# Performance work log

Measured on AMD Instinct MI355X. Metric: run time of the kernel, lower is better.

Reference implementation:

```python
"""Hybrid autoregressive decoder trunk: 4 layers of a macaron hybrid block.

Even layers: token mixing by two parallel head groups sharing ONE combined input
projection and ONE output projection:
  A) multi-head latent attention (low-rank q / kv compression, decoupled rotary key),
  B) chunked causal spatial-gating MLP (gMLP SGU over 128-position chunks).
Odd layers: short gated depthwise convolution mixer (LFM2 style).
Every layer: x += 0.5*FFN_pre(norm x); x += Mixer(norm x); x += 0.5*FFN_post(norm x).
Final RMSNorm.

Inputs:  x (BATCH, SEQ, D_MODEL) float32, positions (BATCH, SEQ) int32, weights.
Output:  (BATCH, SEQ, D_MODEL).
"""
import jax, jax.numpy as jnp
from jax import lax

D_MODEL = 1024
BATCH = 1
SEQ = 16384
DEPTH = 4

MLA_HEADS = 8
QK_NOPE_DIM = 64
QK_ROPE_DIM = 32
V_HEAD_DIM = 64
Q_LORA_RANK = 384
KV_LORA_RANK = 256
ROPE_THETA = 10000.0
Q_BLOCK = 128
SG_GROUPS = 8
SG_GROUP_DIM = 64
SG_WIDTH = SG_GROUPS * SG_GROUP_DIM
SG_CHUNK = 128
CONV_WIDTH = D_MODEL
CONV_K = 3
D_FF = 2816
NORM_EPS = 1e-6

MLA_OUT = MLA_HEADS * V_HEAD_DIM
MIX_WIDTH = MLA_OUT + SG_WIDTH
QK_HEAD_DIM = QK_NOPE_DIM + QK_ROPE_DIM
EVEN_IN = Q_LORA_RANK + KV_LORA_RANK + QK_ROPE_DIM + 2 * SG_WIDTH
N_EVEN = (DEPTH + 1) // 2
N_ODD = DEPTH // 2


def rms_norm(x, g):
    x32 = x.astype(jnp.float32)
    y = x32 * lax.rsqrt(jnp.mean(x32 * x32, axis=-1, keepdims=True) + NORM_EPS)
    return (y * g.astype(jnp.float32)).astype(x.dtype)


def swiglu(h, w_gate, w_up, w_down):
    return (jax.nn.silu(h @ w_gate) * (h @ w_up)) @ w_down


def rope_tables(positions):
    inv_freq = ROPE_THETA ** (-jnp.arange(0, QK_ROPE_DIM, 2, dtype=jnp.float32) / QK_ROPE_DIM)
    ang = positions.astype(jnp.float32)[..., None] * inv_freq
    return jnp.cos(ang), jnp.sin(ang)


def apply_rope(t, cos, sin):
    t32 = t.astype(jnp.float32)
    t1, t2 = jnp.split(t32, 2, axis=-1)
    out = jnp.concatenate([t1 * cos - t2 * sin, t1 * sin + t2 * cos], axis=-1)
    return out.astype(t.dtype)


def mla_attention(q_nope, q_rope, k_nope, k_rope, v):
    B, S, H, _ = q_nope.shape
    nb = S // Q_BLOCK
    scale = QK_HEAD_DIM ** -0.5
    k_idx = jnp.arange(S)

    def to_blocks(t):
        return jnp.moveaxis(t.reshape(B, nb, Q_BLOCK, *t.shape[2:]), 1, 0)

    def one_block(args):
        qn, qr, i = args
        s = (jnp.einsum('bqhd,bkhd->bhqk', qn, k_nope, preferred_element_type=jnp.float32)
             + jnp.einsum('bqhr,bkr->bhqk', qr, k_rope, preferred_element_type=jnp.float32)) * scale
        q_idx = i * Q_BLOCK + jnp.arange(Q_BLOCK)
        s = jnp.where(k_idx[None, :] <= q_idx[:, None], s, -jnp.inf)
        p = jax.nn.softmax(s, axis=-1).astype(v.dtype)
        return jnp.einsum('bhqk,bkhd->bqhd', p, v)

    out = lax.map(one_block, (to_blocks(q_nope), to_blocks(q_rope), jnp.arange(nb)))
    return jnp.moveaxis(out, 0, 1).reshape(B, S, H * V_HEAD_DIM)


def spatial_gating(z, sg_norm, sg_w, sg_b):
    u, v = jnp.split(z, 2, axis=-1)
    v = rms_norm(v, sg_norm)
    B, S, _ = v.shape
    nc = S // SG_CHUNK
    v = v.reshape(B, nc, SG_CHUNK, SG_GROUPS, SG_GROUP_DIM)
    w = sg_w * jnp.tril(jnp.ones((SG_CHUNK, SG_CHUNK), dtype=sg_w.dtype))
    mixed = jnp.einsum('gts,bnsgc->bntgc', w, v) + sg_b.T[None, None, :, :, None]
    return u * mixed.reshape(B, S, SG_WIDTH)


def mla_sgu_mixer(h, cos, sin, w_in, q_norm, w_uq, kv_norm, w_ukv, sg_norm, sg_w, sg_b, w_out):
    B, S, _ = h.shape
    proj = h @ w_in
    c_q, c_kv, k_rope, z = jnp.split(
        proj, [Q_LORA_RANK, Q_LORA_RANK + KV_LORA_RANK, Q_LORA_RANK + KV_LORA_RANK + QK_ROPE_DIM], axis=-1)
    q = (rms_norm(c_q, q_norm) @ w_uq).reshape(B, S, MLA_HEADS, QK_HEAD_DIM)
    q_nope = q[..., :QK_NOPE_DIM]
    q_rope = apply_rope(q[..., QK_NOPE_DIM:], cos[:, :, None, :], sin[:, :, None, :])
    k_rope = apply_rope(k_rope, cos, sin)
    kv = (rms_norm(c_kv, kv_norm) @ w_ukv).reshape(B, S, MLA_HEADS, QK_NOPE_DIM + V_HEAD_DIM)
    k_nope, v = kv[..., :QK_NOPE_DIM], kv[..., QK_NOPE_DIM:]
    attn = mla_attention(q_nope, q_rope, k_nope, k_rope, v)
    sg = spatial_gating(jax.nn.gelu(z, approximate=False), sg_norm, sg_w, sg_b)
    return jnp.concatenate([attn, sg], axis=-1) @ w_out


def short_conv_mixer(h, w_in, conv_w, w_out):
    b_gate, c_gate, z = jnp.split(h @ w_in, 3, axis=-1)
    y = lax.conv_general_dilated(
        c_gate * z, conv_w[:, None, :], window_strides=(1,), padding=[(CONV_K - 1, 0)],
        dimension_numbers=('NWC', 'WIO', 'NWC'), feature_group_count=CONV_WIDTH)
    return (b_gate * y) @ w_out


def setup_inputs(seed: int = 0) -> dict:
    key = jax.random.key(seed)
    keys = iter(jax.random.split(key, 32))
    f32 = jnp.float32

    def dense(shape, fan_in):
        return jax.random.normal(next(keys), shape, f32) * (fan_in ** -0.5)

    def gain(shape):
        return 1.0 + 0.1 * jax.random.normal(next(keys), shape, f32)

    x = jax.random.normal(next(keys), (BATCH, SEQ, D_MODEL), f32)
    offset = jax.random.randint(next(keys), (BATCH, 1), 0, 1024, dtype=jnp.int32)
    positions = offset + jnp.arange(SEQ, dtype=jnp.int32)[None, :]
    return {
        "x": x,
        "positions": positions,
        "ffn_pre_norm": gain((DEPTH, D_MODEL)),
        "ffn_pre_w_gate": dense((DEPTH, D_MODEL, D_FF), D_MODEL),
        "ffn_pre_w_up": dense((DEPTH, D_MODEL, D_FF), D_MODEL),
        "ffn_pre_w_down": dense((DEPTH, D_FF, D_MODEL), D_FF),
        "mix_norm": gain((DEPTH, D_MODEL)),
        "ffn_post_norm": gain((DEPTH, D_MODEL)),
        "ffn_post_w_gate": dense((DEPTH, D_MODEL, D_FF), D_MODEL),
        "ffn_post_w_up": dense((DEPTH, D_MODEL, D_FF), D_MODEL),
        "ffn_post_w_down": dense((DEPTH, D_FF, D_MODEL), D_FF),
        "even_w_in": dense((N_EVEN, D_MODEL, EVEN_IN), D_MODEL),
        "q_norm": gain((N_EVEN, Q_LORA_RANK)),
        "w_uq": dense((N_EVEN, Q_LORA_RANK, MLA_HEADS * QK_HEAD_DIM), Q_LORA_RANK),
        "kv_norm": gain((N_EVEN, KV_LORA_RANK)),
        "w_ukv": dense((N_EVEN, KV_LORA_RANK, MLA_HEADS * (QK_NOPE_DIM + V_HEAD_DIM)), KV_LORA_RANK),
        "sg_norm": gain((N_EVEN, SG_WIDTH)),
        "sg_w": dense((N_EVEN, SG_GROUPS, SG_CHUNK, SG_CHUNK), SG_CHUNK),
        "sg_b": gain((N_EVEN, SG_GROUPS, SG_CHUNK)),
        "even_w_out": dense((N_EVEN, MIX_WIDTH, D_MODEL), MIX_WIDTH),
        "conv_w_in": dense((N_ODD, D_MODEL, 3 * CONV_WIDTH), D_MODEL),
        "conv_w": dense((N_ODD, CONV_K, CONV_WIDTH), CONV_K),
        "conv_w_out": dense((N_ODD, CONV_WIDTH, D_MODEL), CONV_WIDTH),
        "final_norm": gain((D_MODEL,)),
    }


def reference(x, positions, ffn_pre_norm, ffn_pre_w_gate, ffn_pre_w_up, ffn_pre_w_down,
              mix_norm, ffn_post_norm, ffn_post_w_gate, ffn_post_w_up, ffn_post_w_down,
              even_w_in, q_norm, w_uq, kv_norm, w_ukv, sg_norm, sg_w, sg_b, even_w_out,
              conv_w_in, conv_w, conv_w_out, final_norm):
    cos, sin = rope_tables(positions)
    for layer in range(DEPTH):
        x = x + 0.5 * swiglu(rms_norm(x, ffn_pre_norm[layer]),
                             ffn_pre_w_gate[layer], ffn_pre_w_up[layer], ffn_pre_w_down[layer])
        h = rms_norm(x, mix_norm[layer])
        if layer % 2 == 0:
            e = layer // 2
            x = x + mla_sgu_mixer(h, cos, sin, even_w_in[e], q_norm[e], w_uq[e], kv_norm[e],
                                  w_ukv[e], sg_norm[e], sg_w[e], sg_b[e], even_w_out[e])
        else:
            o = layer // 2
            x = x + short_conv_mixer(h, conv_w_in[o], conv_w[o], conv_w_out[o])
        x = x + 0.5 * swiglu(rms_norm(x, ffn_post_norm[layer]),
                             ffn_post_w_gate[layer], ffn_post_w_up[layer], ffn_post_w_down[layer])
    return rms_norm(x, final_norm)
```

## Files before the change

### kernel.hip

```cpp
#include <hip/hip_runtime.h>
#include <hip/hip_cooperative_groups.h>
#include <cstdio>
#include <cstdint>
#include <cmath>
namespace cg = cooperative_groups;
namespace pg8 {
#define PG8_LAS __attribute__((address_space(3)))
typedef unsigned short bf16_t;
typedef short bf16x8 __attribute__((ext_vector_type(8)));
typedef float f32x4 __attribute__((ext_vector_type(4)));
typedef unsigned u32x4 __attribute__((ext_vector_type(4)));
constexpr int BM = 256, BK = 64, HALF = 128, HTB = HALF * BK * 2  , STAGE_BYTES = 8 * HTB, NXCD = 8, WGM = 8;

__host__ __device__ __forceinline__ int lds_byte(int r, int c) { const int st = (r >> 4) * 2 + (c >> 5), rr = r & 15, cc = c & 31, ob = rr * 64 + cc * 2; return st * 1024 + (ob ^ (((ob >> 9) & 1) << 5)); }
__host__ __device__ __forceinline__ void stage_rc(int b, int& R, int& C) { const int st = b / 1024, sb = b % 1024, swz = sb ^ (((sb >> 9) & 1) << 5); R = (st >> 1) * 16 + swz / 64; C = (st & 1) * 32 + (swz % 64) / 2; }
__host__ __device__ __forceinline__ int perm32(int rho) { const int n = rho >> 4, i = rho & 15; return 8 * (i >> 2) + 4 * n + (i & 3); }

struct Unit { int pm, pn; };
struct Gemm { const bf16_t* A; const bf16_t* Bt; int M, N, K, lda, ldb; };

struct StaticOrder {
    int nM, nN, nwg, G, c;
    __host__ __device__ void init(int M, int N, int G_, int c_) { nM = M / BM; nN = N / BM; nwg = nM * nN; G = G_; c = c_; }
    __host__ __device__ bool next(int i, Unit& u) const {
// ... 212 lines not shown
typedef float f32x2 __attribute__((ext_vector_type(2)));
typedef float f32x16 __attribute__((ext_vector_type(16)));
typedef unsigned u32x4 __attribute__((ext_vector_type(4)));
typedef unsigned u32x2 __attribute__((ext_vector_type(2)));

constexpr int S = 16384, DM = 1024, FF = 2816, NGU = 2 * FF;
constexpr int PW = 1792;
constexpr int P_CQ = 0, P_CKV = 384, P_KR = 640, P_U = 768, P_V = 1280;
constexpr int QW = 768;
constexpr float EPS = 1e-6f;
constexpr int NTHREADS = 512, NWAVES = 8;
constexpr int LDS_BYTES = 147456;
constexpr int LDS_MISC = 131072;

constexpr size_t MiB = (size_t)1 << 20;
constexpr size_t OFF_SS = 342 * MiB;
constexpr size_t OFF_ROPE = 2 * MiB;
constexpr size_t OFF_WGU = 4 * MiB;
constexpr size_t OFF_WD = 92 * MiB;
constexpr size_t OFF_WIN = 136 * MiB;
constexpr size_t OFF_WUQ = 143 * MiB;
constexpr size_t OFF_WUKV = 145 * MiB;
constexpr size_t OFF_WOUT = 146 * MiB;
constexpr size_t OFF_WCIN = 150 * MiB;
constexpr size_t OFF_WCOUT = 162 * MiB;
constexpr size_t OFF_XB = 166 * MiB;
constexpr size_t OFF_ACT = 198 * MiB;
constexpr size_t OFF_P = OFF_ACT, OFF_Q = OFF_ACT + 56 * MiB, OFF_KN = OFF_ACT + 80 * MiB, OFF_V = OFF_ACT + 96 * MiB, OFF_MIX = OFF_ACT + 112 * MiB;
constexpr size_t OFF_CZ = OFF_ACT, OFF_BG = OFF_ACT + 32 * MiB, OFF_G = OFF_ACT + 64 * MiB;
constexpr size_t OFF_BAR = 361 * MiB;
constexpr size_t WS_END = 362 * MiB;

struct Params {
    const float* in[24];
    float* out;
    unsigned char* ws;
    float inv_freq[16];
    int step_lo, step_hi;
};

__device__ __forceinline__ float bf2f(unsigned short b) { return __uint_as_float((unsigned)b << 16); }
__device__ __forceinline__ unsigned pk_bf16(float lo, float hi) { return pg8::cvt_pk_bf16(lo, hi); }
__device__ __forceinline__ int crow(int r, int h) { return (r & 3) + 8 * (r >> 2) + 4 * h; }
__device__ __forceinline__ float swap32_max(float v) {
    auto rr = __builtin_amdgcn_permlane32_swap(__float_as_uint(v), __float_as_uint(v), false, false);
    return fmaxf(__uint_as_float(rr[0]), __uint_as_float(rr[1]));
}
__device__ __forceinline__ float swap32_sum(float v) {
    auto rr = __builtin_amdgcn_permlane32_swap(__float_as_uint(v), __float_as_uint(v), false, false);
    return __uint_as_float(rr[0]) + __uint_as_float(rr[1]);
}

__device__ __forceinline__ float row_ss(const float* st, int row, int nsl) {
    const f32x4* q = (const f32x4*)(st + (size_t)row * 16);
    const f32x4 a = q[0], b = q[1];
    float s = ((a[0] + a[1]) + (a[2] + a[3])) + ((b[0] + b[1]) + (b[2] + b[3]));
    if (nsl > 8) { const f32x4 c = q[2]; s += (c[0] + c[1]) + (c[2] + c[3]); }
    if (nsl > 12) { const f32x4 d = q[3]; s += (d[0] + d[1]) + (d[2] + d[3]); }
    return s;
}
__device__ __forceinline__ f32x4 row_ss_part(const float* st, int row, int nsl, int fq) {
    return (4 * fq < nsl) ? ((const f32x4*)(st + (size_t)row * 16))[fq] : (f32x4){0.f, 0.f, 0.f, 0.f};
}
__device__ __forceinline__ float row_ss_fin(const f32x4 v) {
    float s = (v[0] + v[1]) + (v[2] + v[3]);
    s += __shfl_xor(s, 16); s += __shfl_xor(s, 32);
    return s;
}

struct EpiPair {
    static constexpr bool PERM = true, AFTER_DRAIN = false;
    bf16_t* O; int ldo; const float* ss; float inv_dim; int mode;
    __device__ __forceinline__ void operator()(const f32x4 (&acc)[2][2][4][2], const pg8::Unit& u, int wr, int wc, int fr, int fq) const {
        const int row0 = u.pm * 256 + wr * 64 + fr, col0 = u.pn * 128 + wc * 32 + 8 * fq;
        f32x4 sp[2][4]; float rsv[2][4];
#pragma unroll
        for (int ai = 0; ai < 2; ++ai)
#pragma unroll
            for (int m = 0; m < 4; ++m) sp[ai][m] = row_ss_part(ss, row0 + ai * 128 + m * 16, 16, fq);
#pragma unroll
        for (int ai = 0; ai < 2; ++ai)
#pragma unroll
            for (int m = 0; m < 4; ++m) rsv[ai][m] = rsqrtf(row_ss_fin(sp[ai][m]) * inv_dim + EPS);
        if (mode == 0) {
#pragma unroll
            for (int ai = 0; ai < 2; ++ai)
#pragma unroll
                for (int m = 0; m < 4; ++m) {
                    const int row = row0 + ai * 128 + m * 16;
                    const float rs = rsv[ai][m], c1 = rs * -1.4426950408889634f, rs2 = rs * rs;
                    f32x2 h[4];
#pragma unroll
                    for (int n = 0; n < 2; ++n)
#pragma unroll
                        for (int q = 0; q < 2; ++q) {
                            const f32x2 A = {acc[ai][0][m][n][2 * q], acc[ai][0][m][n][2 * q + 1]}, B = {acc[ai][1][m][n][2 * q], acc[ai][1][m][n][2 * q + 1]};
                            const f32x2 ab = A * B, ea = A * c1;
                            f32x2 d; d.x = __builtin_amdgcn_exp2f(ea.x); d.y = __builtin_amdgcn_exp2f(ea.y);
                            d = d + 1.0f;
                            f32x2 r; r.x = __builtin_amdgcn_rcpf(d.x); r.y = __builtin_amdgcn_rcpf(d.y);
                            h[n * 2 + q] = ab * (r * rs2);
                        }
                    u32x4 w; w.x = pk_bf16(h[0].x, h[0].y); w.y = pk_bf16(h[1].x, h[1].y); w.z = pk_bf16(h[2].x, h[2].y); w.w = pk_bf16(h[3].x, h[3].y);
                    *(u32x4*)(O + (size_t)row * ldo + col0) = w;
                }
        } else {
#pragma unroll
            for (int ai = 0; ai < 2; ++ai)
#pragma unroll
                for (int m = 0; m < 4; ++m) {
                    const int row = row0 + ai * 128 + m * 16;
                    const float rs2 = rsv[ai][m] * rsv[ai][m];
                    f32x2 h[4];
#pragma unroll
                    for (int n = 0; n < 2; ++n)
#pragma unroll
                        for (int q = 0; q < 2; ++q) {
                            const f32x2 A = {acc[ai][0][m][n][2 * q], acc[ai][0][m][n][2 * q + 1]}, B = {acc[ai][1][m][n][2 * q], acc[ai][1][m][n][2 * q + 1]};
                            h[n * 2 + q] = (A * B) * rs2;
                        }
                    u32x4 w; w.x = pk_bf16(h[0].x, h[0].y); w.y = pk_bf16(h[1].x, h[1].y); w.z = pk_bf16(h[2].x, h[2].y); w.w = pk_bf16(h[3].x, h[3].y);
                    *(u32x4*)(O + (size_t)row * ldo + col0) = w;
                }
        }
    }
};

struct EpiRes {
    static constexpr bool PERM = true, AFTER_DRAIN = false;
    bf16_t* XB; float* ss_out; float alpha;
    __device__ __forceinline__ void operator()(const f32x4 (&acc)[2][2][4][2], const pg8::Unit& u, int wr, int wc, int fr, int fq) const {
        const int row0 = u.pm * 256 + wr * 64 + fr, col0 = u.pn * 256 + wc * 32 + 8 * fq;
#pragma unroll
        for (int ai = 0; ai < 2; ++ai)
#pragma unroll
            for (int m = 0; m < 4; ++m) {
                const int row = row0 + ai * 128 + m * 16;
                float sq = 0.f;
#pragma unroll
                for (int bj = 0; bj < 2; ++bj) {
                    bf16_t* px = XB + (size_t)row * DM + col0 + bj * 128;
                    const u32x4 xo = *(const u32x4*)px;
                    u32x4 w;
#pragma unroll
                    for (int i = 0; i < 4; ++i) {
                        const float lo = __uint_as_float(xo[i] << 16) + acc[ai][bj][m][i >> 1][(i & 1) * 2] * alpha;
                        const float hi = __uint_as_float(xo[i] & 0xffff0000u) + acc[ai][bj][m][i >> 1][(i & 1) * 2 + 1] * alpha;
                        const unsigned pk = pk_bf16(lo, hi);
                        w[i] = pk;
                        const float rl = __uint_as_float(pk << 16), rh = __uint_as_float(pk & 0xffff0000u);
                        sq += rl * rl + rh * rh;
                    }
                    *(u32x4*)px = w;
                }
                sq += __shfl_xor(sq, 16); sq += __shfl_xor(sq, 32);
                if (fq == 0) ss_out[(size_t)row * 16 + u.pn * 4 + wc] = sq;
                asm volatile("" ::: "memory");
            }
    }
};

struct EpiRow {
    static constexpr bool PERM = true, AFTER_DRAIN = false;
    bf16_t* O; int ldo; int split_tiles; size_t split_stride;
    const float* ss; float inv_dim; int nsl;
    int gelu_from; int rope_pn, rope_bj, rope_wc;
    const float* cs; const float* sn;
    unsigned long long stat_map; float* stb;
    __device__ __forceinline__ void operator()(const f32x4 (&acc)[2][2][4][2], const pg8::Unit& u, int wr, int wc, int fr, int fq) const {
        const int row0 = u.pm * 256 + wr * 64 + fr;
        int colt = u.pn * 256; bf16_t* base = O;
        if (split_tiles && u.pn >= split_tiles) { base += split_stride; colt -= split_tiles * 256; }
        const bool do_gelu = u.pn >= gelu_from;
        f32x4 sp[2][4]; float rsv[2][4];
#pragma unroll
        for (int ai = 0; ai < 2; ++ai)
#pragma unroll
            for (int m = 0; m < 4; ++m) sp[ai][m] = row_ss_part(ss, row0 + ai * 128 + m * 16, nsl, fq);
#pragma unroll
        for (int ai = 0; ai < 2; ++ai)
#pragma unroll
            for (int m = 0; m < 4; ++m) rsv[ai][m] = rsqrtf(row_ss_fin(sp[ai][m]) * inv_dim + EPS);
#pragma unroll
        for (int bj = 0; bj < 2; ++bj) {
            const bool do_rope = (u.pn == rope_pn) && (rope_bj < 0 || (bj == rope_bj && wc == rope_wc));
            const int sidx = (int)((stat_map >> (4 * (u.pn * 2 + bj))) & 15ull);
            float* st = stb + (size_t)(sidx > 0 ? sidx - 1 : 0) * ((size_t)S * 16);
            const int sbase = (int)((0x0a0300u >> (8 * (sidx > 0 ? sidx - 1 : 0))) & 255u);
            const int col0 = colt + bj * 128 + wc * 32 + 8 * fq;
#pragma unroll
            for (int ai = 0; ai < 2; ++ai)
#pragma unroll
                for (int m = 0; m < 4; ++m) {
                    const int row = row0 + ai * 128 + m * 16;
                    const float rs = rsv[ai][m];
                    float v[8];
#pragma unroll
                    for (int n = 0; n < 2; ++n)
#pragma unroll
                        for (int j = 0; j < 4; ++j) v[n * 4 + j] = acc[ai][bj][m][n][j] * rs;
                    if (do_gelu) {
#pragma unroll
                        for (int i = 0; i < 8; i += 2) { const f32x2 g = pg8::gelu_pk((f32x2){v[i], v[i + 1]}); v[i] = g.x; v[i + 1] = g.y; }
                    }
                    if (do_rope) {
                        const f32x4 c0 = *(const f32x4*)(cs + (size_t)row * 16 + 8 * (fq & 1)), c1 = *(const f32x4*)(cs + (size_t)row * 16 + 8 * (fq & 1) + 4);
                        const f32x4 s0 = *(const f32x4*)(sn + (size_t)row * 16 + 8 * (fq & 1)), s1 = *(const f32x4*)(sn + (size_t)row * 16 + 8 * (fq & 1) + 4);
// ... 189 lines not shown
            const bf16x8 af = __builtin_bit_cast(bf16x8, aw);
#pragma unroll
            for (int nt = 0; nt < 2; ++nt) {
                const bf16x8 bfr = *(const LAS bf16x8*)(vT + (size_t)(gl * 64 + 32 * nt + r32) * 136 + sb);
                acc[mt][nt] = __builtin_amdgcn_mfma_f32_32x32x16_bf16(bfr, af, acc[mt][nt], 0, 0, 0);
            }
        }
    }
#pragma unroll
    for (int mt = 0; mt < 2; ++mt) {
        const int tt = 64 * rh + 32 * mt + r32;
        const float bias = sgb[g * 128 + tt];
#pragma unroll
        for (int nt = 0; nt < 2; ++nt)
#pragma unroll
            for (int rg = 0; rg < 4; ++rg) {
                const int col = g * 64 + 32 * nt + 8 * rg + 4 * hi;
                const f32x4 gn = *(const f32x4*)(sgn + col);
                const u32x2 uu = *(const u32x2*)(P + (size_t)(s0 + tt) * PW + P_U + col);
                const float o0 = __uint_as_float(uu.x << 16) * (gn[0] * acc[mt][nt][4 * rg + 0] + bias);
                const float o1 = __uint_as_float(uu.x & 0xffff0000u) * (gn[1] * acc[mt][nt][4 * rg + 1] + bias);
                const float o2 = __uint_as_float(uu.y << 16) * (gn[2] * acc[mt][nt][4 * rg + 2] + bias);
                const float o3 = __uint_as_float(uu.y & 0xffff0000u) * (gn[3] * acc[mt][nt][4 * rg + 3] + bias);
                u32x2 w; w.x = pk_bf16(o0, o1); w.y = pk_bf16(o2, o3);
                *(u32x2*)(MIX + (size_t)(s0 + tt) * DM + 512 + col) = w;
            }
    }
    __syncthreads();
}

constexpr int AT_KSTR = 208, AT_VSTR = 192, AT_KB = 64 * AT_KSTR, AT_VB = 64 * AT_VSTR;
constexpr float ATT_THR = 8.0f;
#define MX3(a, b, c) __builtin_fmaxf(__builtin_fmaxf((a), (b)), (c))
typedef __bf16 bf16x2_t __attribute__((ext_vector_type(2)));
__device__ __forceinline__ unsigned pk2(float lo, float hi) { f32x2 v = {lo, hi}; bf16x2_t b = __builtin_convertvector(v, bf16x2_t); return __builtin_bit_cast(unsigned, b); }
__device__ __forceinline__ float rowmax32(const f32x16& a, const f32x16& b) {
    float x = MX3(a[0], a[1], b[0]), y = MX3(a[2], a[3], b[1]); x = MX3(x, b[2], b[3]);
#pragma unroll
    for (int r = 4; r < 16; r += 4) { x = MX3(x, a[r], a[r + 1]); y = MX3(y, a[r + 2], a[r + 3]); x = MX3(x, b[r], b[r + 1]); y = MX3(y, b[r + 2], b[r + 3]); }
    return swap32_max(__builtin_fmaxf(x, y));
}
__device__ __forceinline__ void attn_kload(bf16x8 (&kf)[12], const LAS unsigned char* Ks, int r32, int hi) {
#pragma unroll
    for (int d0 = 0; d0 < 6; ++d0) {
        kf[2 * d0] = *(const LAS bf16x8*)(Ks + r32 * AT_KSTR + d0 * 32 + hi * 16);
        kf[2 * d0 + 1] = *(const LAS bf16x8*)(Ks + (32 + r32) * AT_KSTR + d0 * 32 + hi * 16);
    }
}
__device__ __forceinline__ void attn_qk(f32x16& s0, f32x16& s1, const bf16x8 (&kf)[12], const bf16x8 (&qf)[6], const f32x16& negm) {
#pragma unroll
    for (int d0 = 0; d0 < 6; ++d0) {
        if (d0 == 0) { s0 = __builtin_amdgcn_mfma_f32_32x32x16_bf16(kf[0], qf[0], negm, 0, 0, 0); s1 = __builtin_amdgcn_mfma_f32_32x32x16_bf16(kf[1], qf[0], negm, 0, 0, 0); }
        else { s0 = __builtin_amdgcn_mfma_f32_32x32x16_bf16(kf[2 * d0], qf[d0], s0, 0, 0, 0); s1 = __builtin_amdgcn_mfma_f32_32x32x16_bf16(kf[2 * d0 + 1], qf[d0], s1, 0, 0, 0); }
    }
}
__device__ __forceinline__ void attn_mask(f32x16& s0, f32x16& s1, int jb, int qrel, int hi) {
#pragma unroll
    for (int r = 0; r < 16; ++r) {
        const int kv = 64 * jb + crow(r, hi);
        if (kv > qrel) s0[r] = -INFINITY;
        if (kv + 32 > qrel) s1[r] = -INFINITY;
    }
}
__device__ __forceinline__ void attn_unit(LAS unsigned char* lds, const bf16_t* __restrict__ Qb, const bf16_t* __restrict__ KN, const bf16_t* __restrict__ Pb,
                                          const bf16_t* __restrict__ Vb, bf16_t* __restrict__ MIX, int h, int qb) {
    int tid_l = threadIdx.x; asm volatile("" : "+v"(tid_l)); const int tid = tid_l, lane = tid & 63, wid = __builtin_amdgcn_readfirstlane(tid >> 6), r32 = lane & 31, hi = lane >> 5;
    const int qrow = qb * 256 + wid * 32 + r32, qrel = 32 * wid + r32;
    bf16x8 qf[6];
    {
        const bf16_t* qp = Qb + (size_t)qrow * QW;
#pragma unroll
        for (int d0 = 0; d0 < 4; ++d0) qf[d0] = *(const bf16x8*)(qp + h * 64 + d0 * 16 + hi * 8);
#pragma unroll
        for (int d0 = 4; d0 < 6; ++d0) qf[d0] = *(const bf16x8*)(qp + 512 + h * 32 + (d0 - 4) * 16 + hi * 8);
    }
    const int NT = 4 * qb + 4;
    const int ra = tid / 12, pa = tid - ra * 12;
    const int cb = 512 + tid, rb = cb / 12, pb = cb - rb * 12;
    const bf16_t* srcA = pa < 8 ? KN + (size_t)ra * 512 + h * 64 + pa * 8 : Pb + (size_t)ra * PW + P_KR + (pa - 8) * 8;
    const size_t strA = pa < 8 ? (size_t)64 * 512 : (size_t)64 * PW;
    const bf16_t* srcB = pb < 8 ? KN + (size_t)rb * 512 + h * 64 + pb * 8 : Pb + (size_t)rb * PW + P_KR + (pb - 8) * 8;
    const size_t strB = pb < 8 ? (size_t)64 * 512 : (size_t)64 * PW;
    const bf16_t* srcV = Vb + (size_t)(tid >> 3) * 512 + h * 64 + (tid & 7) * 8;
    const int dstA = ra * AT_KSTR + pa * 16, dstB = rb * AT_KSTR + pb * 16, dstV = 3 * AT_KB + (tid >> 3) * AT_VSTR + (tid & 7) * 16;
    const bool hasB = tid < 256;
    u32x4 ga, gb = (u32x4){0u, 0u, 0u, 0u}, gv;
    ga = *(const u32x4*)srcA; gv = *(const u32x4*)srcV; if (hasB) gb = *(const u32x4*)srcB;
    *(LAS u32x4*)(lds + dstA) = ga; *(LAS u32x4*)(lds + dstV) = gv; if (hasB) *(LAS u32x4*)(lds + dstB) = gb;
    ga = *(const u32x4*)(srcA + strA); if (hasB) gb = *(const u32x4*)(srcB + strB);
    *(LAS u32x4*)(lds + AT_KB + dstA) = ga; if (hasB) *(LAS u32x4*)(lds + AT_KB + dstB) = gb;
    __syncthreads();
    float mref = 0.f, lrun = 0.f, mxc;
    f32x16 o0, o1, negm, sA0, sA1, sB0, sB1;
#pragma unroll
    for (int r = 0; r < 16; ++r) { o0[r] = 0.f; o1[r] = 0.f; negm[r] = 0.f; }
    const int i16 = lane & 15, vq = i16 >> 2, vp = i16 & 3, vblk = (lane >> 4) & 1;
    const int voff = 3 * AT_KB + (4 * hi + vq) * AT_VSTR + vblk * 32 + vp * 8;
    const bool lead = wid < 4;
    const int wofs = lead ? 1 : 0;
    if (lead) {
        ga = *(const u32x4*)(srcA + 2 * strA); if (hasB) gb = *(const u32x4*)(srcB + 2 * strB); gv = *(const u32x4*)(srcV + (size_t)64 * 512);
        *(LAS u32x4*)(lds + 2 * AT_KB + dstA) = ga; if (hasB) *(LAS u32x4*)(lds + 2 * AT_KB + dstB) = gb; *(LAS u32x4*)(lds + AT_VB + dstV) = gv;
    }
    { bf16x8 kf0[12]; attn_kload(kf0, lds, r32, hi); attn_qk(sA0, sA1, kf0, qf, negm); }
    if (qb == 0) attn_mask(sA0, sA1, 0, qrel, hi);
    mref = rowmax32(sA0, sA1);
#pragma unroll
    for (int r = 0; r < 16; ++r) { sA0[r] -= mref; sA1[r] -= mref; negm[r] = -mref; }
    mxc = 0.f;
    bf16x8 pf[4];
    int m3 = 0;
#define ATT_M3(x) (((x) >= 3) ? (x) - 3 : (x))
#define ATT_BAR() do { asm volatile("s_waitcnt lgkmcnt(0)" ::: "memory"); __builtin_amdgcn_s_barrier(); asm volatile("" ::: "memory"); } while (0)
#define ATT_PART_B(N0, N1, VS) do { \
        const LAS unsigned char* Vs = lds + voff + (VS) * AT_VB; \
        s16x4 vlo[8], vhi[8]; \
        _Pragma("unroll") for (int ks = 0; ks < 4; ++ks) { \
            _Pragma("unroll") for (int db = 0; db < 2; ++db) { \
                const LAS unsigned char* vp0 = Vs + ks * 16 * AT_VSTR + db * 64; \
                vlo[ks * 2 + db] = __builtin_bit_cast(s16x4, __builtin_amdgcn_ds_read_tr16_b64_v4i16((LAS s16x4*)vp0)); \
                vhi[ks * 2 + db] = __builtin_bit_cast(s16x4, __builtin_amdgcn_ds_read_tr16_b64_v4i16((LAS s16x4*)(vp0 + 8 * AT_VSTR))); } } \
        __builtin_amdgcn_sched_barrier(0); \
        _Pragma("unroll") for (int ks = 0; ks < 4; ++ks) { \
            _Pragma("unroll") for (int db = 0; db < 2; ++db) { \
                const s16x4 lo = vlo[ks * 2 + db], hh = vhi[ks * 2 + db]; \
                const bf16x8 vf = (bf16x8){lo[0], lo[1], lo[2], lo[3], hh[0], hh[1], hh[2], hh[3]}; \
                if (db == 0) o0 = __builtin_amdgcn_mfma_f32_32x32x16_bf16(vf, pf[ks], o0, 0, 0, 0); \
                else o1 = __builtin_amdgcn_mfma_f32_32x32x16_bf16(vf, pf[ks], o1, 0, 0, 0); } } \
        mxc = rowmax32(N0, N1); \
        _Pragma("unroll") for (int i_ = 0; i_ < 8; ++i_) { __builtin_amdgcn_sched_group_barrier(0x008, 1, 1); __builtin_amdgcn_sched_group_barrier(0x002, 3, 1); } \
        __builtin_amdgcn_sched_barrier(0); \
    } while (0)
#define ATT_STEP(C0, C1, N0, N1, T) do { \
        const int t_ = (T), w_ = t_ + wofs; \
        if (w_ + 2 < NT) { ga = *(const u32x4*)(srcA + (size_t)(w_ + 2) * strA); if (hasB) gb = *(const u32x4*)(srcB + (size_t)(w_ + 2) * strB); } \
        if (w_ + 1 < NT) gv = *(const u32x4*)(srcV + (size_t)(w_ + 1) * 64 * 512); \
        if (t_ > 0) ATT_PART_B(C0, C1, ATT_M3(m3 + 2)); \
        if (lead) ATT_BAR(); \
        if (__any(mxc > ATT_THR)) { \
            const float dl = fmaxf(mxc, 0.f); mref += dl; const float al = __builtin_amdgcn_exp2f(-dl); lrun *= al; \
            _Pragma("unroll") for (int r = 0; r < 16; ++r) { C0[r] -= dl; C1[r] -= dl; negm[r] = -mref; o0[r] *= al; o1[r] *= al; } \
        } \
        const LAS unsigned char* Kn = lds + ATT_M3(m3 + 1) * AT_KB; \
        bf16x8 kf[12]; attn_kload(kf, Kn, r32, hi); \
        __builtin_amdgcn_sched_barrier(0); \
        attn_qk(N0, N1, kf, qf, negm); \
        float ps0 = 0.f, ps1 = 0.f, ps2 = 0.f, ps3 = 0.f; \
        _Pragma("unroll") for (int r = 0; r < 16; r += 2) { C0[r] = __builtin_amdgcn_exp2f(C0[r]); C1[r] = __builtin_amdgcn_exp2f(C1[r]); C0[r + 1] = __builtin_amdgcn_exp2f(C0[r + 1]); C1[r + 1] = __builtin_amdgcn_exp2f(C1[r + 1]); \
            ps0 += C0[r]; ps1 += C1[r]; ps2 += C0[r + 1]; ps3 += C1[r + 1]; } \
        lrun += (ps0 + ps1) + (ps2 + ps3); \
        _Pragma("unroll") for (int ks = 0; ks < 2; ++ks) { \
            u32x4 w0, w1; \
            w0.x = pk2(C0[8 * ks + 0], C0[8 * ks + 1]); w0.y = pk2(C0[8 * ks + 2], C0[8 * ks + 3]); w0.z = pk2(C0[8 * ks + 4], C0[8 * ks + 5]); w0.w = pk2(C0[8 * ks + 6], C0[8 * ks + 7]); \
            w1.x = pk2(C1[8 * ks + 0], C1[8 * ks + 1]); w1.y = pk2(C1[8 * ks + 2], C1[8 * ks + 3]); w1.z = pk2(C1[8 * ks + 4], C1[8 * ks + 5]); w1.w = pk2(C1[8 * ks + 6], C1[8 * ks + 7]); \
            asm volatile("" : "+v"(w0), "+v"(w1)); \
            pf[ks] = __builtin_bit_cast(bf16x8, w0); pf[2 + ks] = __builtin_bit_cast(bf16x8, w1); } \
        asm volatile("" : "+v"(lrun)); \
        _Pragma("unroll") for (int i_ = 0; i_ < 12; ++i_) { __builtin_amdgcn_sched_group_barrier(0x008, 1, 0); __builtin_amdgcn_sched_group_barrier(0x002, 7, 0); } \
        __builtin_amdgcn_sched_barrier(0); \
        if (t_ + 1 >= 4 * qb) attn_mask(N0, N1, t_ + 1 - 4 * qb, qrel, hi); \
        if (w_ + 2 < NT) { LAS unsigned char* kd = lds + ATT_M3(m3 + 2 + wofs) * AT_KB; *(LAS u32x4*)(kd + dstA) = ga; if (hasB) *(LAS u32x4*)(kd + dstB) = gb; } \
        if (w_ + 1 < NT) *(LAS u32x4*)(lds + ATT_M3(m3 + 1 + wofs) * AT_VB + dstV) = gv; \
        if (!lead) ATT_BAR(); \
        m3 = ATT_M3(m3 + 1); \
    } while (0)
    for (int t = 0; t < NT; t += 2) {
        ATT_STEP(sA0, sA1, sB0, sB1, t);
        ATT_STEP(sB0, sB1, sA0, sA1, t + 1);
    }
    ATT_PART_B(sA0, sA1, ATT_M3(m3 + 2));
    __syncthreads();
#undef ATT_STEP
#undef ATT_PART_B
#undef ATT_BAR
#undef ATT_M3
    const float inv = 1.0f / swap32_sum(lrun);
    bf16_t* op = MIX + (size_t)qrow * DM + h * 64 + 4 * hi;
#pragma unroll
    for (int rg = 0; rg < 4; ++rg) {
        u32x2 w0, w1;
        w0.x = pk_bf16(o0[4 * rg] * inv, o0[4 * rg + 1] * inv); w0.y = pk_bf16(o0[4 * rg + 2] * inv, o0[4 * rg + 3] * inv);
        w1.x = pk_bf16(o1[4 * rg] * inv, o1[4 * rg + 1] * inv); w1.y = pk_bf16(o1[4 * rg + 2] * inv, o1[4 * rg + 3] * inv);
        *(u32x2*)(op + 8 * rg) = w0; *(u32x2*)(op + 32 + 8 * rg) = w1;
    }
}

__global__ void __launch_bounds__(NTHREADS, 2) mega_fwd(Params p) {
    extern __shared__ __attribute__((aligned(16))) unsigned char lds_raw[];
    LAS unsigned char* lds = (LAS unsigned char*)lds_raw;
    cg::grid_group grid = cg::this_grid();
    const int G = gridDim.x, bid = blockIdx.x;
    const int ngw = G * NWAVES;
#define LAUNDER_TID() int tid_l = threadIdx.x; asm volatile("" : "+v"(tid_l)); const int tid = tid_l, lane = tid & 63, wave = __builtin_amdgcn_readfirstlane(tid >> 6), gw = bid * NWAVES + wave; (void)tid; (void)lane; (void)gw;
    unsigned char* ws = p.ws;
    float* ssb = (float*)(ws + OFF_SS);
    bf16_t* XB = (bf16_t*)(ws + OFF_XB);
    const float* cs = (const float*)(ws + OFF_ROPE); const float* sn = cs + S * 16;
    int st = 0;
    const int lo = p.step_lo, hi_ = p.step_hi;
    const bool single = (lo == 0 && hi_ >= 1000);
#define RUN (st >= lo && st < hi_)
#define SYNC() do { if (single) xcd_barrier(xbar); ++st; } while (0)

    volatile LAS unsigned* xst = (volatile LAS unsigned*)(lds + LDS_MISC);
    if (threadIdx.x < 2) xst[threadIdx.x] = 0u;
    __syncthreads();
    XcdBarrier xbar; xbar.bar = (unsigned*)(ws + OFF_BAR); xbar.x = 0; xbar.st = xst;
    if (single) xbar = xcd_barrier_post((unsigned*)(ws + OFF_BAR), xst);
    if (p.step_hi < 0) grid.sync();
    if (RUN) { LAUNDER_TID(); prologue(p, lds, gw, ngw, lane, wave); }
    if (single) xcd_barrier(xbar);
    ++st;

    for (int l = 0; l < 4; ++l) {
        for (int sub = 0; sub < 3; ++sub) {
            const bool is_ffn = (sub != 1), even = ((l & 1) == 0);
            const int e = l >> 1;
            const int kin = l * 3 + sub;
            float* ss_in = ssb + (size_t)kin * S * 16; float* ss_out = ssb + (size_t)(kin + 1) * S * 16;
            float* ss_cq = ssb + (size_t)(13 + 3 * e) * S * 16; float* ss_ckv = ss_cq + (size_t)S * 16; float* ss_v = ss_ckv + (size_t)S * 16;
            if (is_ffn || !even) {
                if (RUN) {
                    pg8::Gemm g; pg8::StaticOrder So; EpiPair E;
                    g.A = XB; g.M = S; g.K = DM; g.lda = DM; g.ldb = DM;
                    if (is_ffn) { g.Bt = (const bf16_t*)(ws + OFF_WGU) + (size_t)(2 * l + (sub == 2)) * NGU * DM; g.N = NGU; E.O = (bf16_t*)(ws + OFF_ACT); E.ldo = FF; E.mode = 0; }
                    else { g.Bt = (const bf16_t*)(ws + OFF_WCIN) + (size_t)e * 3072 * DM; g.N = 2048; E.O = (bf16_t*)(ws + OFF_CZ); E.ldo = DM; E.mode = 1; }
                    E.ss = ss_in; E.inv_dim = 1.0f / DM;
                    So.init(S, g.N, G, bid);
                    pg8::gemm_phase<EpiPair, pg8::StaticOrder, true, true>(lds, g, So, E);
                    if (is_ffn) {
                        const int nfull = (64 * 22) % G, nwk = nfull ? G - nfull : G, wk = nfull ? bid - nfull : bid;
                        if (wk >= 0) {
                            LAUNDER_TID();
                            int a0, a1, b0 = 0, b1 = 0;
                            if (sub == 0) { a0 = 6 * l + 3; a1 = 6 * l + 6; if (l == 0) { b0 = 24; b1 = 28; } }
                            else if (l < 3) { const int ln = l + 1; a0 = 6 * ln; a1 = 6 * ln + 3; if (ln & 1) { b0 = 32 + 2 * (ln >> 1); b1 = b0 + 2; } else { b0 = 24 + 4 * (ln >> 1); b1 = b0 + 4; } }
                            else { a0 = 0; a1 = 0; }
                            convert_jobs(p, lds, a0, a1, wk * NWAVES + wave, nwk * NWAVES, lane, wave);
                            convert_jobs(p, lds, b0, b1, wk * NWAVES + wave, nwk * NWAVES, lane, wave);
                        }
                    }
                }
            }
            if (!is_ffn) {
                const int ng = even ? 3 : 1;
                for (int gi = 0; gi < ng; ++gi) {
                    if (RUN) {
                        pg8::Gemm g; pg8::StaticOrder So; EpiRow E;
                        g.M = S; E.split_tiles = 0; E.split_stride = 0; E.gelu_from = 1 << 20; E.rope_pn = -1; E.rope_bj = -1; E.rope_wc = 0; E.cs = cs; E.sn = sn;
                        E.stat_map = 0ull; E.stb = ss_cq;
                        if (!even) {
                            g.A = XB; g.lda = DM; g.K = DM; g.ldb = DM; g.Bt = (const bf16_t*)(ws + OFF_WCIN) + (size_t)e * 3072 * DM + (size_t)2048 * DM; g.N = 1024;
                            E.O = (bf16_t*)(ws + OFF_BG); E.ldo = DM; E.ss = ss_in; E.inv_dim = 1.0f / DM; E.nsl = 16;
                        } else if (gi == 0) {
                            g.A = XB; g.lda = DM; g.K = DM; g.ldb = DM; g.Bt = (const bf16_t*)(ws + OFF_WIN) + (size_t)e * PW * DM; g.N = PW;
                            E.O = (bf16_t*)(ws + OFF_P); E.ldo = PW; E.ss = ss_in; E.inv_dim = 1.0f / DM; E.nsl = 16;
                            E.gelu_from = 3; E.rope_pn = 2; E.rope_bj = 1; E.rope_wc = 0;
                            E.stat_map = 0x1ull | (0x1ull << 4) | (0x1ull << 8) | (0x2ull << 12) | (0x2ull << 16) | (0x3ull << 40) | (0x3ull << 44) | (0x3ull << 48) | (0x3ull << 52);
// ... 128 lines not shown
```

Measured before the change: 3.684 ms.

## Restructure attention K/V pipeline to 4-slot ring with one barrier per step pair

The attention loop drops the 3-slot rotating buffer with staggered lead/trail wave barriers. It uses a 4-slot K/V ring that is prefetched two tiles ahead and synchronised with one __syncthreads per pair of steps, with the PV product folded back into each step. Separately, the SwiGLU epilogue is rewritten to apply rsqrt to both operands and use __expf plus rcp inside a single loop that branches on mode per element. The intent is likely a simpler and more regular schedule. The risks are more LDS use, longer register lifetimes for the prefetch registers, and losing the wave-staggered overlap.

```diff
diff --git a/kernel.hip b/kernel.hip
--- a/kernel.hip
+++ b/kernel.hip
@@ -318,47 +318,23 @@
         for (int ai = 0; ai < 2; ++ai)
 #pragma unroll
             for (int m = 0; m < 4; ++m) rsv[ai][m] = rsqrtf(row_ss_fin(sp[ai][m]) * inv_dim + EPS);
-        if (mode == 0) {
-#pragma unroll
-            for (int ai = 0; ai < 2; ++ai)
-#pragma unroll
-                for (int m = 0; m < 4; ++m) {
-                    const int row = row0 + ai * 128 + m * 16;
-                    const float rs = rsv[ai][m], c1 = rs * -1.4426950408889634f, rs2 = rs * rs;
-                    f32x2 h[4];
-#pragma unroll
-                    for (int n = 0; n < 2; ++n)
-#pragma unroll
-                        for (int q = 0; q < 2; ++q) {
-                            const f32x2 A = {acc[ai][0][m][n][2 * q], acc[ai][0][m][n][2 * q + 1]}, B = {acc[ai][1][m][n][2 * q], acc[ai][1][m][n][2 * q + 1]};
-                            const f32x2 ab = A * B, ea = A * c1;
-                            f32x2 d; d.x = __builtin_amdgcn_exp2f(ea.x); d.y = __builtin_amdgcn_exp2f(ea.y);
-                            d = d + 1.0f;
-                            f32x2 r; r.x = __builtin_amdgcn_rcpf(d.x); r.y = __builtin_amdgcn_rcpf(d.y);
-                            h[n * 2 + q] = ab * (r * rs2);
-                        }
-                    u32x4 w; w.x = pk_bf16(h[0].x, h[0].y); w.y = pk_bf16(h[1].x, h[1].y); w.z = pk_bf16(h[2].x, h[2].y); w.w = pk_bf16(h[3].x, h[3].y);
-                    *(u32x4*)(O + (size_t)row * ldo + col0) = w;
-                }
-        } else {
-#pragma unroll
-            for (int ai = 0; ai < 2; ++ai)
-#pragma unroll
-                for (int m = 0; m < 4; ++m) {
-                    const int row = row0 + ai * 128 + m * 16;
-                    const float rs2 = rsv[ai][m] * rsv[ai][m];
-                    f32x2 h[4];
-#pragma unroll
-                    for (int n = 0; n < 2; ++n)
-#pragma unroll
-                        for (int q = 0; q < 2; ++q) {
-                            const f32x2 A = {acc[ai][0][m][n][2 * q], acc[ai][0][m][n][2 * q + 1]}, B = {acc[ai][1][m][n][2 * q], acc[ai][1][m][n][2 * q + 1]};
-                            h[n * 2 + q] = (A * B) * rs2;
-                        }
-                    u32x4 w; w.x = pk_bf16(h[0].x, h[0].y); w.y = pk_bf16(h[1].x, h[1].y); w.z = pk_bf16(h[2].x, h[2].y); w.w = pk_bf16(h[3].x, h[3].y);
-                    *(u32x4*)(O + (size_t)row * ldo + col0) = w;
-                }
-        }
+#pragma unroll
+        for (int ai = 0; ai < 2; ++ai)
+#pragma unroll
+            for (int m = 0; m < 4; ++m) {
+                const int row = row0 + ai * 128 + m * 16;
+                const float rs = rsv[ai][m];
+                float h[8];
+#pragma unroll
+                for (int n = 0; n < 2; ++n)
+#pragma unroll
+                    for (int j = 0; j < 4; ++j) {
+                        const float a = acc[ai][0][m][n][j] * rs, b = acc[ai][1][m][n][j] * rs;
+                        h[n * 4 + j] = (mode == 0) ? a * __builtin_amdgcn_rcpf(1.0f + __expf(-a)) * b : a * b;
+                    }
+                u32x4 w; w.x = pk_bf16(h[0], h[1]); w.y = pk_bf16(h[2], h[3]); w.z = pk_bf16(h[4], h[5]); w.w = pk_bf16(h[6], h[7]);
+                *(u32x4*)(O + (size_t)row * ldo + col0) = w;
+            }
     }
 };
 
@@ -714,44 +690,64 @@
     const bf16_t* srcB = pb < 8 ? KN + (size_t)rb * 512 + h * 64 + pb * 8 : Pb + (size_t)rb * PW + P_KR + (pb - 8) * 8;
     const size_t strB = pb < 8 ? (size_t)64 * 512 : (size_t)64 * PW;
     const bf16_t* srcV = Vb + (size_t)(tid >> 3) * 512 + h * 64 + (tid & 7) * 8;
-    const int dstA = ra * AT_KSTR + pa * 16, dstB = rb * AT_KSTR + pb * 16, dstV = 3 * AT_KB + (tid >> 3) * AT_VSTR + (tid & 7) * 16;
+    const int dstA = ra * AT_KSTR + pa * 16, dstB = rb * AT_KSTR + pb * 16, dstV = 4 * AT_KB + (tid >> 3) * AT_VSTR + (tid & 7) * 16;
     const bool hasB = tid < 256;
-    u32x4 ga, gb = (u32x4){0u, 0u, 0u, 0u}, gv;
-    ga = *(const u32x4*)srcA; gv = *(const u32x4*)srcV; if (hasB) gb = *(const u32x4*)srcB;
-    *(LAS u32x4*)(lds + dstA) = ga; *(LAS u32x4*)(lds + dstV) = gv; if (hasB) *(LAS u32x4*)(lds + dstB) = gb;
-    ga = *(const u32x4*)(srcA + strA); if (hasB) gb = *(const u32x4*)(srcB + strB);
-    *(LAS u32x4*)(lds + AT_KB + dstA) = ga; if (hasB) *(LAS u32x4*)(lds + AT_KB + dstB) = gb;
+    u32x4 ga, gb = (u32x4){0u, 0u, 0u, 0u}, gv, ha, hb = (u32x4){0u, 0u, 0u, 0u}, hv;
+    {
+        const u32x4 k0a = *(const u32x4*)srcA, k1a = *(const u32x4*)(srcA + strA), k2a = *(const u32x4*)(srcA + 2 * strA);
+        const u32x4 v0 = *(const u32x4*)srcV, v1 = *(const u32x4*)(srcV + (size_t)64 * 512);
+        u32x4 k0b = gb, k1b = gb, k2b = gb;
+        if (hasB) { k0b = *(const u32x4*)srcB; k1b = *(const u32x4*)(srcB + strB); k2b = *(const u32x4*)(srcB + 2 * strB); }
+        *(LAS u32x4*)(lds + dstA) = k0a; *(LAS u32x4*)(lds + AT_KB + dstA) = k1a; *(LAS u32x4*)(lds + 2 * AT_KB + dstA) = k2a;
+        *(LAS u32x4*)(lds + dstV) = v0; *(LAS u32x4*)(lds + AT_VB + dstV) = v1;
+        if (hasB) { *(LAS u32x4*)(lds + dstB) = k0b; *(LAS u32x4*)(lds + AT_KB + dstB) = k1b; *(LAS u32x4*)(lds + 2 * AT_KB + dstB) = k2b; }
+    }
     __syncthreads();
     float mref = 0.f, lrun = 0.f, mxc;
     f32x16 o0, o1, negm, sA0, sA1, sB0, sB1;
 #pragma unroll
     for (int r = 0; r < 16; ++r) { o0[r] = 0.f; o1[r] = 0.f; negm[r] = 0.f; }
     const int i16 = lane & 15, vq = i16 >> 2, vp = i16 & 3, vblk = (lane >> 4) & 1;
-    const int voff = 3 * AT_KB + (4 * hi + vq) * AT_VSTR + vblk * 32 + vp * 8;
-    const bool lead = wid < 4;
-    const int wofs = lead ? 1 : 0;
-    if (lead) {
-        ga = *(const u32x4*)(srcA + 2 * strA); if (hasB) gb = *(const u32x4*)(srcB + 2 * strB); gv = *(const u32x4*)(srcV + (size_t)64 * 512);
-        *(LAS u32x4*)(lds + 2 * AT_KB + dstA) = ga; if (hasB) *(LAS u32x4*)(lds + 2 * AT_KB + dstB) = gb; *(LAS u32x4*)(lds + AT_VB + dstV) = gv;
-    }
+    const int voff = 4 * AT_KB + (4 * hi + vq) * AT_VSTR + vblk * 32 + vp * 8;
     { bf16x8 kf0[12]; attn_kload(kf0, lds, r32, hi); attn_qk(sA0, sA1, kf0, qf, negm); }
     if (qb == 0) attn_mask(sA0, sA1, 0, qrel, hi);
     mref = rowmax32(sA0, sA1);
 #pragma unroll
     for (int r = 0; r < 16; ++r) { sA0[r] -= mref; sA1[r] -= mref; negm[r] = -mref; }
     mxc = 0.f;
-    bf16x8 pf[4];
-    int m3 = 0;
-#define ATT_M3(x) (((x) >= 3) ? (x) - 3 : (x))
-#define ATT_BAR() do { asm volatile("s_waitcnt lgkmcnt(0)" ::: "memory"); __builtin_amdgcn_s_barrier(); asm volatile("" ::: "memory"); } while (0)
-#define ATT_PART_B(N0, N1, VS) do { \
-        const LAS unsigned char* Vs = lds + voff + (VS) * AT_VB; \
+    __syncthreads();
+#define ATT_STEP(C0, C1, N0, N1, T) do { \
+        const int t_ = (T); \
+        if (__any(mxc > ATT_THR)) { \
+            const float dl = fmaxf(mxc, 0.f); mref += dl; const float al = __builtin_amdgcn_exp2f(-dl); lrun *= al; \
+            _Pragma("unroll") for (int r = 0; r < 16; ++r) { C0[r] -= dl; C1[r] -= dl; negm[r] = -mref; o0[r] *= al; o1[r] *= al; } \
+        } \
+        const LAS unsigned char* Kn = lds + ((t_ + 1) & 3) * AT_KB; \
+        bf16x8 kf[12]; attn_kload(kf, Kn, r32, hi); \
+        __builtin_amdgcn_sched_barrier(0); \
+        attn_qk(N0, N1, kf, qf, negm); \
+        float ps0 = 0.f, ps1 = 0.f, ps2 = 0.f, ps3 = 0.f; \
+        _Pragma("unroll") for (int r = 0; r < 16; r += 2) { C0[r] = __builtin_amdgcn_exp2f(C0[r]); C1[r] = __builtin_amdgcn_exp2f(C1[r]); C0[r + 1] = __builtin_amdgcn_exp2f(C0[r + 1]); C1[r + 1] = __builtin_amdgcn_exp2f(C1[r + 1]); \
+            ps0 += C0[r]; ps1 += C1[r]; ps2 += C0[r + 1]; ps3 += C1[r + 1]; } \
+        lrun += (ps0 + ps1) + (ps2 + ps3); \
+        bf16x8 pf[4]; \
+        _Pragma("unroll") for (int ks = 0; ks < 2; ++ks) { \
+            u32x4 w0, w1; \
+            w0.x = pk2(C0[8 * ks + 0], C0[8 * ks + 1]); w0.y = pk2(C0[8 * ks + 2], C0[8 * ks + 3]); w0.z = pk2(C0[8 * ks + 4], C0[8 * ks + 5]); w0.w = pk2(C0[8 * ks + 6], C0[8 * ks + 7]); \
+            w1.x = pk2(C1[8 * ks + 0], C1[8 * ks + 1]); w1.y = pk2(C1[8 * ks + 2], C1[8 * ks + 3]); w1.z = pk2(C1[8 * ks + 4], C1[8 * ks + 5]); w1.w = pk2(C1[8 * ks + 6], C1[8 * ks + 7]); \
+            asm volatile("" : "+v"(w0), "+v"(w1)); \
+            pf[ks] = __builtin_bit_cast(bf16x8, w0); pf[2 + ks] = __builtin_bit_cast(bf16x8, w1); } \
+        asm volatile("" : "+v"(lrun)); \
+        _Pragma("unroll") for (int i_ = 0; i_ < 12; ++i_) { __builtin_amdgcn_sched_group_barrier(0x008, 1, 0); __builtin_amdgcn_sched_group_barrier(0x002, 7, 0); } \
+        __builtin_amdgcn_sched_barrier(0); \
+        const LAS unsigned char* Vs = lds + voff + (t_ & 3) * AT_VB; \
         s16x4 vlo[8], vhi[8]; \
         _Pragma("unroll") for (int ks = 0; ks < 4; ++ks) { \
             _Pragma("unroll") for (int db = 0; db < 2; ++db) { \
                 const LAS unsigned char* vp0 = Vs + ks * 16 * AT_VSTR + db * 64; \
                 vlo[ks * 2 + db] = __builtin_bit_cast(s16x4, __builtin_amdgcn_ds_read_tr16_b64_v4i16((LAS s16x4*)vp0)); \
                 vhi[ks * 2 + db] = __builtin_bit_cast(s16x4, __builtin_amdgcn_ds_read_tr16_b64_v4i16((LAS s16x4*)(vp0 + 8 * AT_VSTR))); } } \
+        if (t_ + 1 >= 4 * qb) attn_mask(N0, N1, t_ + 1 - 4 * qb, qrel, hi); \
         __builtin_amdgcn_sched_barrier(0); \
         _Pragma("unroll") for (int ks = 0; ks < 4; ++ks) { \
             _Pragma("unroll") for (int db = 0; db < 2; ++db) { \
@@ -763,49 +759,19 @@
         _Pragma("unroll") for (int i_ = 0; i_ < 8; ++i_) { __builtin_amdgcn_sched_group_barrier(0x008, 1, 1); __builtin_amdgcn_sched_group_barrier(0x002, 3, 1); } \
         __builtin_amdgcn_sched_barrier(0); \
     } while (0)
-#define ATT_STEP(C0, C1, N0, N1, T) do { \
-        const int t_ = (T), w_ = t_ + wofs; \
-        if (w_ + 2 < NT) { ga = *(const u32x4*)(srcA + (size_t)(w_ + 2) * strA); if (hasB) gb = *(const u32x4*)(srcB + (size_t)(w_ + 2) * strB); } \
-        if (w_ + 1 < NT) gv = *(const u32x4*)(srcV + (size_t)(w_ + 1) * 64 * 512); \
-        if (t_ > 0) ATT_PART_B(C0, C1, ATT_M3(m3 + 2)); \
-        if (lead) ATT_BAR(); \
-        if (__any(mxc > ATT_THR)) { \
-            const float dl = fmaxf(mxc, 0.f); mref += dl; const float al = __builtin_amdgcn_exp2f(-dl); lrun *= al; \
-            _Pragma("unroll") for (int r = 0; r < 16; ++r) { C0[r] -= dl; C1[r] -= dl; negm[r] = -mref; o0[r] *= al; o1[r] *= al; } \
-        } \
-        const LAS unsigned char* Kn = lds + ATT_M3(m3 + 1) * AT_KB; \
-        bf16x8 kf[12]; attn_kload(kf, Kn, r32, hi); \
-        __builtin_amdgcn_sched_barrier(0); \
-        attn_qk(N0, N1, kf, qf, negm); \
-        float ps0 = 0.f, ps1 = 0.f, ps2 = 0.f, ps3 = 0.f; \
-        _Pragma("unroll") for (int r = 0; r < 16; r += 2) { C0[r] = __builtin_amdgcn_exp2f(C0[r]); C1[r] = __builtin_amdgcn_exp2f(C1[r]); C0[r + 1] = __builtin_amdgcn_exp2f(C0[r + 1]); C1[r + 1] = __builtin_amdgcn_exp2f(C1[r + 1]); \
-            ps0 += C0[r]; ps1 += C1[r]; ps2 += C0[r + 1]; ps3 += C1[r + 1]; } \
-        lrun += (ps0 + ps1) + (ps2 + ps3); \
-        _Pragma("unroll") for (int ks = 0; ks < 2; ++ks) { \
-            u32x4 w0, w1; \
-            w0.x = pk2(C0[8 * ks + 0], C0[8 * ks + 1]); w0.y = pk2(C0[8 * ks + 2], C0[8 * ks + 3]); w0.z = pk2(C0[8 * ks + 4], C0[8 * ks + 5]); w0.w = pk2(C0[8 * ks + 6], C0[8 * ks + 7]); \
-            w1.x = pk2(C1[8 * ks + 0], C1[8 * ks + 1]); w1.y = pk2(C1[8 * ks + 2], C1[8 * ks + 3]); w1.z = pk2(C1[8 * ks + 4], C1[8 * ks + 5]); w1.w = pk2(C1[8 * ks + 6], C1[8 * ks + 7]); \
-            asm volatile("" : "+v"(w0), "+v"(w1)); \
-            pf[ks] = __builtin_bit_cast(bf16x8, w0); pf[2 + ks] = __builtin_bit_cast(bf16x8, w1); } \
-        asm volatile("" : "+v"(lrun)); \
-        _Pragma("unroll") for (int i_ = 0; i_ < 12; ++i_) { __builtin_amdgcn_sched_group_barrier(0x008, 1, 0); __builtin_amdgcn_sched_group_barrier(0x002, 7, 0); } \
-        __builtin_amdgcn_sched_barrier(0); \
-        if (t_ + 1 >= 4 * qb) attn_mask(N0, N1, t_ + 1 - 4 * qb, qrel, hi); \
-        if (w_ + 2 < NT) { LAS unsigned char* kd = lds + ATT_M3(m3 + 2 + wofs) * AT_KB; *(LAS u32x4*)(kd + dstA) = ga; if (hasB) *(LAS u32x4*)(kd + dstB) = gb; } \
-        if (w_ + 1 < NT) *(LAS u32x4*)(lds + ATT_M3(m3 + 1 + wofs) * AT_VB + dstV) = gv; \
-        if (!lead) ATT_BAR(); \
-        m3 = ATT_M3(m3 + 1); \
-    } while (0)
     for (int t = 0; t < NT; t += 2) {
+        const bool m3 = (t + 3 < NT), m4 = (t + 4 < NT), v2 = (t + 2 < NT);
+        if (m3) { ga = *(const u32x4*)(srcA + (size_t)(t + 3) * strA); if (hasB) gb = *(const u32x4*)(srcB + (size_t)(t + 3) * strB); hv = *(const u32x4*)(srcV + (size_t)(t + 3) * 64 * 512); }
+        if (m4) { ha = *(const u32x4*)(srcA + (size_t)(t + 4) * strA); if (hasB) hb = *(const u32x4*)(srcB + (size_t)(t + 4) * strB); }
+        if (v2) gv = *(const u32x4*)(srcV + (size_t)(t + 2) * 64 * 512);
         ATT_STEP(sA0, sA1, sB0, sB1, t);
         ATT_STEP(sB0, sB1, sA0, sA1, t + 1);
-    }
-    ATT_PART_B(sA0, sA1, ATT_M3(m3 + 2));
-    __syncthreads();
+        if (m3) { LAS unsigned char* kd = lds + ((t + 3) & 3) * AT_KB; *(LAS u32x4*)(kd + dstA) = ga; if (hasB) *(LAS u32x4*)(kd + dstB) = gb; *(LAS u32x4*)(lds + ((t + 3) & 3) * AT_VB + dstV) = hv; }
+        if (m4) { LAS unsigned char* kd = lds + ((t + 4) & 3) * AT_KB; *(LAS u32x4*)(kd + dstA) = ha; if (hasB) *(LAS u32x4*)(kd + dstB) = hb; }
+        if (v2) *(LAS u32x4*)(lds + ((t + 2) & 3) * AT_VB + dstV) = gv;
+        __syncthreads();
+    }
 #undef ATT_STEP
-#undef ATT_PART_B
-#undef ATT_BAR
-#undef ATT_M3
     const float inv = 1.0f / swap32_sum(lrun);
     bf16_t* op = MIX + (size_t)qrow * DM + h * 64 + 4 * hi;
 #pragma unroll
```

Result: no change. 3.659 ms (-0.7%).
